# Performance work log

Hardware: AMD Instinct MI355X
Metric: run time of the kernel (lower is better)

## Reference

```python
import math, functools
import jax, jax.numpy as jnp
from jax import lax

D_MODEL = 2048
BATCH = 4
SEQ = 2048
DEPTH = 1
DEC_BATCH = 32
DEC_SEQ = 1
PAST_LEN = 8192

HEAD_DIM = 64
C_MIX = D_MODEL
N_ATT_HEADS = C_MIX // (2 * HEAD_DIM)
N_RW_HEADS = C_MIX // (2 * HEAD_DIM)
C_ATT = N_ATT_HEADS * HEAD_DIM
C_RW = N_RW_HEADS * HEAD_DIM
DIL_WINDOWS = (128, 512, 2048)
DIL_RATES = (1, 4, 16)
MAX_WINDOW = max(DIL_WINDOWS)
Q_BLOCK = 128
ATT_SCALE = HEAD_DIM ** -0.5
W_LORA = 64
A_LORA = 64
G_LORA = 160
C_SHIFT = 3 * C_RW + W_LORA + A_LORA + G_LORA
C_IN = 3 * C_ATT + C_SHIFT
D_FF = 256 * ((8 * D_MODEL // 3 + 255) // 256)
CONV_W = 3
NORM_EPS = 1e-6
LNX_EPS = HEAD_DIM * 1e-5


def rms_norm(x, g, eps=NORM_EPS):
    xf = x.astype(jnp.float32)
    y = xf * lax.rsqrt(jnp.mean(xf * xf, axis=-1, keepdims=True) + eps)
    return (y * g.astype(jnp.float32)).astype(x.dtype)


def _softmax_av(s, vals, spec):
    m = jnp.max(s, axis=-1, keepdims=True)
    e = jnp.exp(s - m)
    den = jnp.sum(e, axis=-1, keepdims=True)
    o = jnp.einsum(spec, e / den, vals.astype(jnp.float32))
    return o, (m + jnp.log(den))[..., 0]


def _mix_branches(outs, lses):
    wts = jax.nn.softmax(jnp.stack(lses, 0), axis=0)
    return jnp.einsum('nbth,nbthe->bthe', wts, jnp.stack(outs, 0))


def _dilated_branch_prompt(q, k, v, rate, n_back):
    B, S, H, E = q.shape
    L = S // rate
    qb = math.gcd(L, Q_BLOCK)
    nblk = L // qb
    qr = q.reshape(B, nblk, qb, rate, H, E)
    pad = ((0, 0), (n_back, 0), (0, 0), (0, 0), (0, 0))
    kp = jnp.pad(k.reshape(B, L, rate, H, E), pad)
    vp = jnp.pad(v.reshape(B, L, rate, H, E), pad)
    idx = jnp.arange(nblk)[:, None] * qb + jnp.arange(qb + n_back)[None, :]
    kb = kp[:, idx]
    vb = vp[:, idx]
    s = jnp.einsum('bnqrhe,bnkrhe->bnrhqk', qr, kb, preferred_element_type=jnp.float32) * ATT_SCALE
    i = jnp.arange(qb)[:, None]
    c = jnp.arange(qb + n_back)[None, :]
    blk = jnp.arange(nblk)[:, None, None]
    mask = (c >= i) & (c <= i + n_back) & (blk * qb + c >= n_back)
    s = jnp.where(mask[None, :, None, None], s, -jnp.inf)
    o, lse = _softmax_av(s, vb, 'bnrhqk,bnkrhe->bnqrhe')
    o = o.reshape(B, S, H, E)
    lse = lse.transpose(0, 1, 4, 2, 3).reshape(B, S, H)
    return o, lse


def dilated_attention_prompt(q, k, v):
    outs, lses = [], []
    for win, rate in zip(DIL_WINDOWS, DIL_RATES):
        o, lse = _dilated_branch_prompt(q, k, v, rate, win // rate)
        outs.append(o)
        lses.append(lse)
    return _mix_branches(outs, lses).astype(q.dtype)


def dilated_attention_sample(q, k, v, k_cache, v_cache):
    T = q.shape[1]
    W = k_cache.shape[1]
    k_all = jnp.concatenate([k_cache.astype(k.dtype), k], axis=1)
    v_all = jnp.concatenate([v_cache.astype(v.dtype), v], axis=1)
    outs, lses = [], []
    for win, rate in zip(DIL_WINDOWS, DIL_RATES):
        n_back = win // rate
        idx = W + jnp.arange(T)[:, None] - rate * jnp.arange(n_back + 1)[None, :]
        valid = idx >= 0
        idx = jnp.maximum(idx, 0)
        kg = k_all[:, idx]
        vg = v_all[:, idx]
        s = jnp.einsum('bthe,btkhe->bhtk', q, kg, preferred_element_type=jnp.float32) * ATT_SCALE
        s = jnp.where(valid[None, None], s, -jnp.inf)
        o, lse = _softmax_av(s, vg, 'bhtk,btkhe->bthe')
        outs.append(o)
        lses.append(lse.transpose(0, 2, 1))
    return _mix_branches(outs, lses).astype(q.dtype)


def rwkv7_group(cols, prev_cols, wkv0, rw_mu, rw_w0, rw_w_up, rw_a0, rw_a_up, rw_g_up,
                rw_k_k, rw_k_a, rw_r_k, rw_lnx_w, rw_lnx_b):
    f32 = jnp.float32
    B, T, _ = cols.shape
    H, E = N_RW_HEADS, HEAD_DIM
    shifted = jnp.concatenate([prev_cols.astype(cols.dtype), cols[:, :-1]], axis=1)
    xs = cols + rw_mu * (shifted - cols)
    r, k, v, wd, ad, gd = jnp.split(
        xs, [C_RW, 2 * C_RW, 3 * C_RW, 3 * C_RW + W_LORA, 3 * C_RW + W_LORA + A_LORA], axis=-1)
    w = -jax.nn.softplus(-(rw_w0 + jnp.tanh(wd) @ rw_w_up).astype(f32)) - 0.5
    decay = jnp.exp(-jnp.exp(w)).reshape(B, T, H, E)
    a = jax.nn.sigmoid((rw_a0 + ad @ rw_a_up).astype(f32)).reshape(B, T, H, E)
    g = jax.nn.sigmoid(gd) @ rw_g_up
    hs = lambda t: t.astype(f32).reshape(B, T, H, E)
    kh, rh, vh = hs(k), hs(r), hs(v)
    kk = kh * rw_k_k.astype(f32).reshape(H, E)
    kk = kk / jnp.maximum(jnp.linalg.norm(kk, axis=-1, keepdims=True), 1e-12)
    k_eff = kh * (1.0 + (a - 1.0) * rw_k_a.astype(f32).reshape(H, E))
    a_vec = -kk
    b_vec = kk * a

    def step(S, inp):
        rt, wt, kt, vt, at, bt = inp
        sa = jnp.einsum('bhij,bhj->bhi', S, at)
        S = S * wt[:, :, None, :] + sa[..., None] * bt[:, :, None, :] + vt[..., None] * kt[:, :, None, :]
        return S, jnp.einsum('bhij,bhj->bhi', S, rt)

    tm = lambda t: jnp.moveaxis(t, 1, 0)
    S_T, ys = lax.scan(step, wkv0.astype(f32), (tm(rh), tm(decay), tm(k_eff), tm(vh), tm(a_vec), tm(b_vec)))
    y = jnp.moveaxis(ys, 0, 1)
    mean = jnp.mean(y, axis=-1, keepdims=True)
    var = jnp.mean(jnp.square(y - mean), axis=-1, keepdims=True)
    yn = (y - mean) * lax.rsqrt(var + LNX_EPS) * rw_lnx_w.astype(f32).reshape(H, E) + rw_lnx_b.astype(f32).reshape(H, E)
    bonus = jnp.sum(rh * k_eff * rw_r_k.astype(f32).reshape(H, E), axis=-1, keepdims=True) * vh
    out = (yn + bonus).reshape(B, T, C_RW).astype(cols.dtype) * g
    return out, cols[:, -1:], S_T


def decoder_layer(x, attend, rw_prev, wkv0, ffn_prev, norm_mix_g, w_in, att_out_g, rw_mu, rw_w0, rw_w_up,
                  rw_a0, rw_a_up, rw_g_up, rw_k_k, rw_k_a, rw_r_k, rw_lnx_w, rw_lnx_b, w_o,
                  norm_ffn_g, ffn_w_up, ffn_conv_w, ffn_conv_b, ffn_w_down):
    B, T, _ = x.shape
    H, E = N_ATT_HEADS, HEAD_DIM
    h = rms_norm(x, norm_mix_g)
    p = h @ w_in
    q = p[..., :C_ATT].reshape(B, T, H, E)
    k = p[..., C_ATT:2 * C_ATT].reshape(B, T, H, E)
    v = p[..., 2 * C_ATT:3 * C_ATT].reshape(B, T, H, E)
    o_att = attend(q, k, v)
    o_att = rms_norm(o_att, att_out_g.reshape(H, E)).reshape(B, T, C_ATT)
    o_rw, rw_last, wkv_T = rwkv7_group(p[..., 3 * C_ATT:], rw_prev, wkv0, rw_mu, rw_w0, rw_w_up, rw_a0,
                                       rw_a_up, rw_g_up, rw_k_k, rw_k_a, rw_r_k, rw_lnx_w, rw_lnx_b)
    x = x + jnp.concatenate([o_att, o_rw], axis=-1) @ w_o
    h2 = rms_norm(x, norm_ffn_g)
    u = h2 @ ffn_w_up
    up = jnp.concatenate([ffn_prev.astype(u.dtype), u], axis=1)
    c = ffn_conv_b + sum(ffn_conv_w[j] * up[:, j:j + T] for j in range(CONV_W))
    gate, val = jnp.split(c, 2, axis=-1)
    x = x + (jax.nn.silu(gate) * val) @ ffn_w_down
    return x, k, v, rw_last, wkv_T, up[:, -(CONV_W - 1):]


def setup_inputs(seed: int = 0) -> dict:
    key = jax.random.key(seed)
    ks = jax.random.split(key, 28)
    win_buf = min(MAX_WINDOW, PAST_LEN)
    nrm = lambda kk, shape, scale=1.0: scale * jax.random.normal(kk, shape, jnp.float32)
    L = DEPTH
    return {
        "x_prompt": nrm(ks[0], (BATCH, SEQ, D_MODEL)),
        "x_sample": nrm(ks[1], (DEC_BATCH, DEC_SEQ, D_MODEL)),
        "cache_att_k": nrm(ks[2], (L, DEC_BATCH, win_buf, N_ATT_HEADS, HEAD_DIM)),
        "cache_att_v": nrm(ks[3], (L, DEC_BATCH, win_buf, N_ATT_HEADS, HEAD_DIM)),
        "state_rwkv_shift": nrm(ks[4], (L, DEC_BATCH, 1, C_SHIFT)),
        "state_rwkv_wkv": nrm(ks[5], (L, DEC_BATCH, N_RW_HEADS, HEAD_DIM, HEAD_DIM), 0.3),
        "state_ffn_conv": nrm(ks[6], (L, DEC_BATCH, CONV_W - 1, 2 * D_FF)),
        "norm_mix_g": 1.0 + nrm(ks[7], (L, D_MODEL), 0.02),
        "w_in": nrm(ks[8], (L, D_MODEL, C_IN), D_MODEL ** -0.5),
        "att_out_g": 1.0 + nrm(ks[9], (L, C_ATT), 0.02),
        "rw_mu": jax.random.uniform(ks[10], (L, C_SHIFT), jnp.float32),
        "rw_w0": jax.random.uniform(ks[11], (L, C_RW), jnp.float32, minval=-5.0, maxval=0.0),
        "rw_w_up": nrm(ks[12], (L, W_LORA, C_RW), 0.5 * W_LORA ** -0.5),
        "rw_a0": nrm(ks[13], (L, C_RW), 0.5),
        "rw_a_up": nrm(ks[14], (L, A_LORA, C_RW), A_LORA ** -0.5),
        "rw_g_up": nrm(ks[15], (L, G_LORA, C_RW), G_LORA ** -0.5),
        "rw_k_k": 0.85 + nrm(ks[16], (L, C_RW), 0.05),
        "rw_k_a": 1.0 + nrm(ks[17], (L, C_RW), 0.05),
        "rw_r_k": nrm(ks[18], (L, C_RW), 0.1),
        "rw_lnx_w": 1.0 + nrm(ks[19], (L, C_RW), 0.02),
        "rw_lnx_b": nrm(ks[20], (L, C_RW), 0.02),
        "w_o": nrm(ks[21], (L, C_MIX, D_MODEL), C_MIX ** -0.5),
        "norm_ffn_g": 1.0 + nrm(ks[22], (L, D_MODEL), 0.02),
        "ffn_w_up": nrm(ks[23], (L, D_MODEL, 2 * D_FF), D_MODEL ** -0.5),
        "ffn_conv_w": nrm(ks[24], (L, CONV_W, 2 * D_FF), CONV_W ** -0.5),
        "ffn_conv_b": nrm(ks[25], (L, 2 * D_FF), 0.02),
        "ffn_w_down": nrm(ks[26], (L, D_FF, D_MODEL), D_FF ** -0.5),
        "norm_final_g": 1.0 + nrm(ks[27], (D_MODEL,), 0.02),
    }


def reference(x_prompt, x_sample, cache_att_k, cache_att_v, state_rwkv_shift, state_rwkv_wkv, state_ffn_conv,
              norm_mix_g, w_in, att_out_g, rw_mu, rw_w0, rw_w_up, rw_a0, rw_a_up, rw_g_up, rw_k_k, rw_k_a,
              rw_r_k, rw_lnx_w, rw_lnx_b, w_o, norm_ffn_g, ffn_w_up, ffn_conv_w, ffn_conv_b, ffn_w_down,
              norm_final_g):
    B, S, _ = x_prompt.shape
    win_p = min(MAX_WINDOW, S)
    rw_prev_p = jnp.zeros((B, 1, C_SHIFT), x_prompt.dtype)
    wkv_p0 = jnp.zeros((B, N_RW_HEADS, HEAD_DIM, HEAD_DIM), jnp.float32)
    ffn_prev_p = jnp.zeros((B, CONV_W - 1, 2 * D_FF), x_prompt.dtype)
    xp, xs = x_prompt, x_sample
    pk, pv, prw, pwkv, pffn = [], [], [], [], []
    sk, sv, srw, swkv, sffn = [], [], [], [], []
    for l in range(DEPTH):
        lp = dict(norm_mix_g=norm_mix_g[l], w_in=w_in[l], att_out_g=att_out_g[l], rw_mu=rw_mu[l],
                  rw_w0=rw_w0[l], rw_w_up=rw_w_up[l], rw_a0=rw_a0[l], rw_a_up=rw_a_up[l], rw_g_up=rw_g_up[l],
                  rw_k_k=rw_k_k[l], rw_k_a=rw_k_a[l], rw_r_k=rw_r_k[l], rw_lnx_w=rw_lnx_w[l],
                  rw_lnx_b=rw_lnx_b[l], w_o=w_o[l], norm_ffn_g=norm_ffn_g[l], ffn_w_up=ffn_w_up[l],
                  ffn_conv_w=ffn_conv_w[l], ffn_conv_b=ffn_conv_b[l], ffn_w_down=ffn_w_down[l])
        xp, kp_, vp_, rwp, wkvp, ffp = decoder_layer(xp, dilated_attention_prompt, rw_prev_p, wkv_p0,
# ... rest of the reference not shown
```

## Files before the change

### kernel.hip

```cpp
#include <hip/hip_runtime.h>
#include <hip/hip_cooperative_groups.h>
#include <cstdio>
#include <cstdint>
#include <cstring>
namespace cg = cooperative_groups;

#define DI __device__ __forceinline__
#define LAS __attribute__((address_space(3)))
typedef unsigned short bf16_t;
typedef short bf16x8 __attribute__((ext_vector_type(8)));
typedef float f32x4 __attribute__((ext_vector_type(4)));
typedef float f32x16 __attribute__((ext_vector_type(16)));
typedef unsigned u32x4 __attribute__((ext_vector_type(4)));
typedef unsigned u32x2 __attribute__((ext_vector_type(2)));

constexpr int D = 2048, MP = 8192, MS = 32, MT = 8224, MPAD = 8448, SEQ = 2048;
constexpr int CIN = 6432, NIN = 6656, CSH = 3360, FF2 = 11264, FF = 5632;
constexpr int NLO = 3072, KLO = 384;
constexpr int NS = 16, SEGL = 128, TB = 8;
constexpr int NTHREADS = 512, NWAVES = 8;
constexpr int LDS_BYTES = 131072 + 16384;

constexpr size_t O_YP = 0;
constexpr size_t O_YS = O_YP + (size_t)MP * D;
// ... 195 lines not shown
    _Pragma("unroll") for (int ai = 0; ai < 2; ++ai) _Pragma("unroll") for (int m = 0; m < 4; ++m) { const int row = row0 + ai * 128 + m * 16; \
    _Pragma("unroll") for (int bj = 0; bj < 2; ++bj) _Pragma("unroll") for (int n = 0; n < 2; ++n) { const int col = col0 + bj * 128 + n * 16; const f32x4 v = acc[ai][bj][m][n] * rs[ai][m];

struct EpiIn {
    bf16_t *Qb, *Kb, *Vb; bf16_t* RW; float* out;
    DI void operator()(const AccT& acc, const pg8::Unit& u, int wr, int wc, int fr, int fq) const {
        const int reg = u.pn < 4 ? 0 : (u.pn < 8 ? 1 : (u.pn < 12 ? 2 : 3));
        EPI_LOOP_BEGIN
            if (row < MT) {
                if (reg == 0) {
                    constexpr float QS_ = 0.125f * 1.44269504088896f;
                    u32x2 w; w.x = cvt_pk(v[0] * QS_, v[1] * QS_); w.y = cvt_pk(v[2] * QS_, v[3] * QS_);
                    *(u32x2*)(row < MP ? Qb + hm64(row, col >> 6) + (col & 63) : Qb + (size_t)row * 1024 + col) = w;
                } else if (reg == 1 || reg == 2) {
                    const int c = col - (reg == 1 ? 1024 : 2048);
                    float* o = row < MP ? out + (reg == 1 ? O_PK : O_PV) + (size_t)row * 1024 + c : out + (reg == 1 ? O_SK : O_SV) + (size_t)(row - MP) * 1024 + c;
                    *(f32x4*)o = v;
                    if (row < MP) { u32x2 w; w.x = cvt_pk(v[0], v[1]); w.y = cvt_pk(v[2], v[3]);
                        *(u32x2*)((reg == 1 ? Kb : Vb) + hm64(row, c >> 6) + (c & 63)) = w; }
                } else {
                    const int c = col - 3072;
                    if (c < CSH) {
                        { u32x2 w; w.x = cvt_pk(v[0], v[1]); w.y = cvt_pk(v[2], v[3]); *(u32x2*)(RW + (size_t)row * CSH + c) = w; }
                        if (row >= MP) *(f32x4*)(out + O_SRW + (size_t)(row - MP) * CSH + c) = v;
                        else if ((row & (SEQ - 1)) == SEQ - 1) *(f32x4*)(out + O_PRW + (size_t)(row >> 11) * CSH + c) = v;
                    }
                }
            }
        EPI_LOOP_END
    }
};
struct EpiBf {
    bf16_t* C; int ldc;
    DI void operator()(const AccT& acc, const pg8::Unit& u, int wr, int wc, int fr, int fq) const {
        const int row0 = u.pm * 256 + wr * 64 + fr, col0 = u.pn * 256 + wc * 32 + 4 * fq;
#pragma unroll
        for (int ai = 0; ai < 2; ++ai)
#pragma unroll
            for (int m = 0; m < 4; ++m) { const int row = row0 + ai * 128 + m * 16;
#pragma unroll
                for (int bj = 0; bj < 2; ++bj)
#pragma unroll
                    for (int n = 0; n < 2; ++n) { const int col = col0 + bj * 128 + n * 16; const f32x4 v = acc[ai][bj][m][n];
                        u32x2 w; w.x = cvt_pk(v[0], v[1]); w.y = cvt_pk(v[2], v[3]);
                        *(u32x2*)(C + (size_t)row * ldc + col) = w; }
                asm volatile("" ::: "memory");
            }
    }
};
struct EpiWo {
    const float *xp; const float* gf; float* X1; bf16_t* H; float* RSS;
    DI void operator()(const AccT& acc, const pg8::Unit& u, int wr, int wc, int fr, int fq) const {
        const int row0 = u.pm * 256 + wr * 64 + fr, col0 = u.pn * 256 + wc * 32 + 4 * fq;
#pragma unroll
        for (int ai = 0; ai < 2; ++ai)
#pragma unroll
            for (int m = 0; m < 4; ++m) {
                const int row = row0 + ai * 128 + m * 16; float ss = 0.f;
#pragma unroll
                for (int bj = 0; bj < 2; ++bj)
#pragma unroll
                    for (int n = 0; n < 2; ++n) {
                        const int col = col0 + bj * 128 + n * 16;
                        const f32x4 x1 = *(const f32x4*)(xp + (size_t)row * D + col) + acc[ai][bj][m][n];
                        *(f32x4*)(X1 + (size_t)row * D + col) = x1;
                        const f32x4 gg = *(const f32x4*)(gf + col);
                        u32x2 w; w.x = cvt_pk(x1[0] * gg[0], x1[1] * gg[1]); w.y = cvt_pk(x1[2] * gg[2], x1[3] * gg[3]);
                        *(u32x2*)(H + (size_t)row * D + col) = w;
                        ss += (x1[0] * x1[0] + x1[1] * x1[1]) + (x1[2] * x1[2] + x1[3] * x1[3]);
                    }
                ss += __shfl_xor(ss, 16); ss += __shfl_xor(ss, 32);
                if (fq == 0) atomic_add_f32(RSS + row, ss);
            }
    }
};
#define DPP_MOV(v, ctrl) __int_as_float(__builtin_amdgcn_update_dpp(0, __float_as_int(v), (ctrl), 0xf, 0xf, false))
#define DPP_SHR(oldv, v, ctrl) __int_as_float(__builtin_amdgcn_update_dpp(__float_as_int(oldv), __float_as_int(v), (ctrl), 0xf, 0xf, false))
struct EpiUpF {
    bf16_t* ACT; float* out; const float* RSS; const float* cw; const float* cb; float* EDGE; LAS float* xch;
    DI void operator()(const AccT& acc, const pg8::Unit& u, int wr, int wc, int fr, int fq) const {
        const int wave = wr * 4 + wc, row0 = u.pm * 256 + wr * 64 + fr, f0 = u.pn * 128 + wc * 32 + 4 * fq;
#define UPF_RS(ai_, m_) rsqrtf(RSS[row0 + (ai_) * 128 + (m_) * 16] * (1.f / D) + 1e-6f)
        if (fr >= 14) {
#pragma unroll
            for (int ai = 0; ai < 2; ++ai)
#pragma unroll
                for (int bj = 0; bj < 2; ++bj)
#pragma unroll
                    for (int n = 0; n < 2; ++n)
                        *(LAS f32x4*)(xch + wave * 256 + ((((ai * 2 + (fr - 14)) * 2 + bj) * 2 + n) * 4 + fq) * 4) = acc[ai][bj][3][n] * UPF_RS(ai, 3);
        }
        asm volatile("s_waitcnt lgkmcnt(0)" ::: "memory"); __builtin_amdgcn_s_barrier(); asm volatile("" ::: "memory");
        __builtin_amdgcn_s_barrier(); asm volatile("" ::: "memory");
        const bool prompt = u.pm < MP / 256;
#pragma unroll
        for (int n = 0; n < 2; ++n) {
            const int f = f0 + 16 * n;
            asm volatile("" ::: "memory");
            const f32x4 w0g = *(const f32x4*)(cw + f), w1g = *(const f32x4*)(cw + FF2 + f), w2g = *(const f32x4*)(cw + 2 * FF2 + f), bg = *(const f32x4*)(cb + f);
#pragma unroll
            for (int ai = 0; ai < 2; ++ai) {
                const bool have = (wr == 1) || (ai == 1);
                const int nbw = wr == 1 ? wave - 4 : wave + 4, nai = wr == 1 ? ai : 0;
                f32x4 pg = {0.f, 0.f, 0.f, 0.f}, pv = {0.f, 0.f, 0.f, 0.f};
                if (have && fr >= 14) {
                    pg = *(const LAS f32x4*)(xch + nbw * 256 + ((((nai * 2 + (fr - 14)) * 2 + 0) * 2 + n) * 4 + fq) * 4);
                    pv = *(const LAS f32x4*)(xch + nbw * 256 + ((((nai * 2 + (fr - 14)) * 2 + 1) * 2 + n) * 4 + fq) * 4);
                }
#pragma unroll
                for (int m = 0; m < 4; ++m) {
                    const int row = row0 + ai * 128 + m * 16;
                    const float rsm = UPF_RS(ai, m);
                    const f32x4 g = acc[ai][0][m][n] * rsm, v = acc[ai][1][m][n] * rsm;
                    float o[4];
#pragma unroll
                    for (int e = 0; e < 4; ++e) {
                        const float g1 = DPP_SHR(DPP_MOV(pg[e], 0x121), g[e], 0x111), g2 = DPP_SHR(DPP_MOV(pg[e], 0x122), g[e], 0x112);
                        const float cg = bg[e] + w0g[e] * g2 + w1g[e] * g1 + w2g[e] * g[e];
                        o[e] = cg * __builtin_amdgcn_rcpf(1.f + __expf(-cg));
                    }
                    {
                        const f32x4 w0v = *(const f32x4*)(cw + FF + f), w1v = *(const f32x4*)(cw + FF2 + FF + f), w2v = *(const f32x4*)(cw + 2 * FF2 + FF + f), bv = *(const f32x4*)(cb + FF + f);
#pragma unroll
                        for (int e = 0; e < 4; ++e) {
                            const float v1 = DPP_SHR(DPP_MOV(pv[e], 0x121), v[e], 0x111), v2 = DPP_SHR(DPP_MOV(pv[e], 0x122), v[e], 0x112);
                            o[e] *= bv[e] + w0v[e] * v2 + w1v[e] * v1 + w2v[e] * v[e];
                        }
                        asm volatile("" ::: "memory");
                    }
                    const int tr = wr * 64 + ai * 128 + m * 16 + fr;
                    if (prompt) {
                        u32x2 w; w.x = cvt_pk(o[0], o[1]); w.y = cvt_pk(o[2], o[3]);
                        *(u32x2*)((char*)ACT + ((unsigned)row * (unsigned)FF + (unsigned)f) * 2u) = w;
                    }
                    if (prompt ? (tr < 2 || tr >= 254) : tr < MS) {
                        const int er = prompt ? u.pm * 4 + (tr < 2 ? tr : tr - 252) : 128 + tr;
                        float* ed = (float*)((char*)EDGE + ((unsigned)er * (unsigned)FF2 + (unsigned)f) * 4u);
                        *(f32x4*)ed = g; *(f32x4*)(ed + FF) = v;
                    }
                    pg = g; pv = v;
                }
            }
        }
    }
#undef UPF_RS
};
#ifndef MK_P11_SCALE
#define MK_P11_SCALE 1.0f
#endif
struct EpiDn {
    float* X1;
    DI void operator()(const AccT& acc, const pg8::Unit& u, int wr, int wc, int fr, int fq) const {
        EPI_LOOP_BEGIN
            if (row < MT) { float* p = X1 + (size_t)row * D + col; *(f32x4*)p = *(const f32x4*)p + v * MK_P11_SCALE; }
        EPI_LOOP_END
    }
};

template <bool UPPERM = false>
DI void transpose_item(const float* W, int K, int N, bf16_t* WT, int ldt, float* scr, int item, int lane) {
    const int nblk = N / 32, kb = item / nblk, nb = item % nblk, k0 = 64 * kb, n0 = 32 * nb;
    const int d0 = UPPERM ? (((n0 < FF ? n0 : n0 - FF) >> 7) * 256 + (n0 < FF ? 0 : 128) + ((n0 < FF ? n0 : n0 - FF) & 127)) : n0;
    {
        f32x4 v[8];
#pragma unroll
        for (int i = 0; i < 8; ++i) v[i] = *(const f32x4*)(W + (size_t)(k0 + 8 * i + (lane >> 3)) * N + n0 + 4 * (lane & 7));
#pragma unroll
        for (int i = 0; i < 8; ++i) { float* d = scr + (8 * i + (lane >> 3)) * 33 + 4 * (lane & 7); d[0] = v[i].x; d[1] = v[i].y; d[2] = v[i].z; d[3] = v[i].w; }
    }
    __builtin_amdgcn_fence(__ATOMIC_RELEASE, "wavefront"); asm volatile("s_waitcnt lgkmcnt(0)" ::: "memory");
    const int c = lane & 7;
#pragma unroll
    for (int j = 0; j < 4; ++j) { const int n = (lane >> 3) + 8 * j; const float* s = scr + (8 * c) * 33 + n;
        u32x4 o; o.x = pk2(s[0 * 33], s[1 * 33]); o.y = pk2(s[2 * 33], s[3 * 33]); o.z = pk2(s[4 * 33], s[5 * 33]); o.w = pk2(s[6 * 33], s[7 * 33]);
        *(u32x4*)(WT + (size_t)(d0 + n) * ldt + k0 + 8 * c) = o; }
    asm volatile("s_waitcnt lgkmcnt(0)" ::: "memory");
}
DI void rms_row_bf16(const float* xrow, const float* g, bf16_t* orow, int lane) {
    const f32x4* xr = (const f32x4*)xrow + lane; const f32x4* gr = (const f32x4*)g + lane;
    f32x4 v[8]; float s = 0.f;
#pragma unroll
    for (int j = 0; j < 8; ++j) { v[j] = xr[64 * j]; s += (v[j].x * v[j].x + v[j].y * v[j].y) + (v[j].z * v[j].z + v[j].w * v[j].w); }
    const float rstd = rsqrtf(wave_sum(s) * (1.f / D) + 1e-6f);
    u32x2* o8 = (u32x2*)orow + lane;
#pragma unroll
    for (int j = 0; j < 8; ++j) { const f32x4 gg = gr[64 * j]; u32x2 w; w.x = pk2(v[j].x * rstd * gg.x, v[j].y * rstd * gg.y); w.y = pk2(v[j].z * rstd * gg.z, v[j].w * rstd * gg.w); o8[64 * j] = w; }
}
DI void rms_row_f32(const float* xrow, const float* g, float* orow, int lane) {
    const f32x4* xr = (const f32x4*)xrow + lane; const f32x4* gr = (const f32x4*)g + lane;
    f32x4 v[8]; float s = 0.f;
#pragma unroll
    for (int j = 0; j < 8; ++j) { v[j] = xr[64 * j]; s += (v[j].x * v[j].x + v[j].y * v[j].y) + (v[j].z * v[j].z + v[j].w * v[j].w); }
    const float rstd = rsqrtf(wave_sum(s) * (1.f / D) + 1e-6f);
    f32x4* o = (f32x4*)orow + lane;
#pragma unroll
    for (int j = 0; j < 8; ++j) { const f32x4 gg = gr[64 * j]; o[64 * j] = v[j] * rstd * gg; }
}
DI void zero_row_bf16(bf16_t* orow, int ncols, int lane) {
    for (int c = lane * 8; c < ncols; c += 512) *(u32x4*)(orow + c) = (u32x4){0u, 0u, 0u, 0u};
}

DI void phase_prologue(const Args& a, unsigned char* lds, int gw, int ngw, int lane, int wave) {
    unsigned char* ws = a.ws;
    float* scr = (float*)(lds + wave * 16384);
    bf16_t* Win = (bf16_t*)(ws + WS_WIN); bf16_t* Wlo = (bf16_t*)(ws + WS_WLO);
    constexpr int IT_IN = (D / 64) * (CIN / 32);
    for (int it = gw; it < IT_IN; it += ngw) transpose_item(a.in[I_WIN], D, CIN, Win, D, scr, it, lane);
    for (int r = CIN + gw; r < NIN; r += ngw) zero_row_bf16(Win + (size_t)r * D, D, lane);
    {
        const int gt = gw * 64 + lane, ngt = ngw * 64;
        for (int i = gt; i < NLO * KLO; i += ngt) {
            const int n = i / KLO, k = i % KLO; float v = 0.f;
            if (n < 1024) { if (k < 64) v = a.in[I_WUP][k * 1024 + n]; }
            else if (n < 2048) { if (k >= 64 && k < 128) v = a.in[I_AUP][(k - 64) * 1024 + (n - 1024)]; }
            else { if (k >= 128 && k < 288) v = a.in[I_GUP][(k - 128) * 1024 + (n - 2048)]; }
            Wlo[i] = (bf16_t)bf_rne(v);
        }
    }
    { float* RSS = (float*)(ws + WS_RSS); for (int i = gw * 64 + lane; i < MPAD; i += ngw * 64) RSS[i] = 0.f; }
    bf16_t* H = (bf16_t*)(ws + WS_H);
    for (int m = gw; m < MPAD; m += ngw) {
        if (m < MT) rms_row_bf16(m < MP ? a.in[I_XP] + (size_t)m * D : a.in[I_XS] + (size_t)(m - MP) * D, a.in[I_NMG], H + (size_t)m * D, lane);
        else zero_row_bf16(H + (size_t)m * D, D, lane);
    }
}


DI void convert_wo_wup(const Args& a, unsigned char* lds, int wi, int nw, int wave, int lane) {
    float* scr = (float*)(lds + wave * 16384);
    constexpr int IT_O = (D / 64) * (D / 32), IT_UP = (D / 64) * (FF2 / 32);
    for (int it = wi; it < IT_O + IT_UP; it += nw) {
        if (it < IT_O) transpose_item(a.in[I_WO], D, D, (bf16_t*)(a.ws + WS_WO), D, scr, it, lane);
        else transpose_item<true>(a.in[I_FUP], D, FF2, (bf16_t*)(a.ws + WS_WUP), D, scr, it - IT_O, lane);
    }
}
DI void convert_wdn(const Args& a, unsigned char* lds, int wi, int nw, int wave, int lane) {
    float* scr = (float*)(lds + wave * 16384);
    constexpr int IT_DN = (FF / 64) * (D / 32);
    for (int it = wi; it < IT_DN; it += nw) transpose_item(a.in[I_FDN], FF, D, (bf16_t*)(a.ws + WS_WDN), FF, scr, it, lane);
}

DI float rw_prev_val(const Args& a, const bf16_t* RW, int m, int j) {
    if (m < MP) return (m & (SEQ - 1)) == 0 ? 0.f : bf2f(RW[(size_t)(m - 1) * CSH + j]);
    return a.in[I_SSH][(size_t)(m - MP) * CSH + j];
}
DI void lora_input_row(const Args& a, int m, int lane) {
    bf16_t* ALO = (bf16_t*)(a.ws + WS_ALO) + (size_t)m * KLO;
    if (m >= MT) { for (int c = lane; c < KLO; c += 64) ALO[c] = 0; return; }
    const bf16_t* RW = (const bf16_t*)(a.ws + WS_RW);
    const bf16_t* cur = RW + (size_t)m * CSH;
    for (int c = lane; c < KLO; c += 64) {
        float v = 0.f;
        if (c < 288) {
            const int j = 3072 + c; const float x = bf2f(cur[j]), p = rw_prev_val(a, RW, m, j); const float xs = x + a.in[I_MU][j] * (p - x);
            v = c < 64 ? 1.f - 2.f * __builtin_amdgcn_rcpf(1.f + __expf(2.f * xs)) : (c < 128 ? xs : __builtin_amdgcn_rcpf(1.f + __expf(-xs)));
        }
        ALO[c] = (bf16_t)bf_rne(v);
    }
}

DI int crow(int reg, int h) { return (reg & 3) + 8 * (reg >> 2) + 4 * h; }
typedef short s16x4 __attribute__((ext_vector_type(4)));
constexpr int VPITCH = 192;
DI void attn_prompt_unit(const Args& a, unsigned char* lds, int unit, int wave, int lane) {
    const bf16_t* Qb = (const bf16_t*)(a.ws + WS_QB); const bf16_t* Kb = (const bf16_t*)(a.ws + WS_KB); const bf16_t* Vb = (const bf16_t*)(a.ws + WS_VB);
    bf16_t* PO = (bf16_t*)(a.ws + WS_PART); float* PML = (float*)(a.ws + WS_PML);
    LAS unsigned char* img = (LAS unsigned char*)lds + wave * (32 * VPITCH);
    const int blk = unit & 63, br = (unit >> 6) % 3, bh = unit / 192, b = bh >> 4, h = bh & 15;
    const int rate = br == 0 ? 1 : (br == 1 ? 4 : 16), L = SEQ / rate, bpc = L / 32;
    const int rho = blk / bpc, l0 = (blk % bpc) * 32;
    const int r = lane & 31, hh = lane >> 5;
    const int mq = b * SEQ + rho + rate * (l0 + r);
    bf16x8 qf[4];
#pragma unroll
    for (int ks = 0; ks < 4; ++ks) qf[ks] = *(const bf16x8*)(Qb + ((size_t)bh * SEQ + rho + rate * (l0 + r)) * 64 + ks * 16 + 8 * hh);
    f32x16 o0, o1;
#pragma unroll
    for (int i = 0; i < 16; ++i) { o0[i] = 0.f; o1[i] = 0.f; }
    float mrun = -1e30f, lrun = 0.f;
    const int lq = l0 + r;
    const int c0 = l0 >= 128 ? 0 : (128 - l0) >> 5;
    const bf16_t* kbase = Kb + ((size_t)bh * SEQ + rho) * 64 + 8 * hh;
    const bf16_t* vbase = Vb + ((size_t)bh * SEQ + rho) * 64 + 8 * (lane & 7);
    bf16x8 kreg[4]; u32x4 vreg[4];
#define AT_PREFETCH(ch_) do { const int lk0_ = l0 - 128 + 32 * (ch_); \
        _Pragma("unroll") for (int ks = 0; ks < 4; ++ks) kreg[ks] = *(const bf16x8*)(kbase + (size_t)(rate * (lk0_ + r)) * 64 + ks * 16); \
        _Pragma("unroll") for (int i = 0; i < 4; ++i) vreg[i] = *(const u32x4*)(vbase + (size_t)(rate * (lk0_ + 8 * i + (lane >> 3))) * 64); } while (0)
    AT_PREFETCH(c0);
    const int i16 = lane & 15, tq = i16 >> 2, tp = i16 & 3, g16 = (lane >> 4) & 1;
    const unsigned troff = (unsigned)((4 * hh + tq) * VPITCH + g16 * 32 + 8 * tp);
    for (int ch = c0; ch < 5; ++ch) {
        const int lk0 = l0 - 128 + 32 * ch;
        bf16x8 kf[4];
#pragma unroll
        for (int ks = 0; ks < 4; ++ks) kf[ks] = kreg[ks];
#pragma unroll
        for (int i = 0; i < 4; ++i) *(LAS u32x4*)(img + (8 * i + (lane >> 3)) * VPITCH + 16 * (lane & 7)) = vreg[i];
        if (ch + 1 < 5) AT_PREFETCH(ch + 1);
        f32x16 st;
#pragma unroll
        for (int i = 0; i < 16; ++i) st[i] = 0.f;
#pragma unroll
        for (int ks = 0; ks < 4; ++ks) st = __builtin_amdgcn_mfma_f32_32x32x16_bf16(kf[ks], qf[ks], st, 0, 0, 0);
        float cmax = -1e30f;
        if (ch == 0 || ch == 4) {
#pragma unroll
            for (int i = 0; i < 16; ++i) { const int lk = lk0 + crow(i, hh); const bool ok = (lk <= lq) && (lk >= lq - 128); st[i] = ok ? st[i] : -1e30f; }
// ... 289 lines not shown
#pragma unroll
            for (int kk = 0; kk < 16; ++kk) {
                const float af = Ssh[(16 * ib + l16) * 65 + 4 * kk + lq];
                const float b0 = Psh[(4 * kk + lq) * 64 + 16 * jb0 + l16], b1 = Psh[(4 * kk + lq) * 64 + 16 * (jb0 + 1) + l16];
                n0 = __builtin_amdgcn_mfma_f32_16x16x4f32(af, b0, n0, 0, 0, 0);
                n1 = __builtin_amdgcn_mfma_f32_16x16x4f32(af, b1, n1, 0, 0, 0);
            }
        }
        WG_BAR_LDS();
        S0 = n0; S1 = n1;
    }
    float* so = a.out + O_PWKV + (size_t)chain * 4096;
#pragma unroll
    for (int i = 0; i < 4; ++i) { const int row = 16 * ib + 4 * lq + i; so[row * 64 + 16 * jb0 + l16] = S0[i]; so[row * 64 + 16 * (jb0 + 1) + l16] = S1[i]; }
}
DI bf16x8 cvt8(const f32x4 lo, const f32x4 hi) { u32x4 p; p.x = pk2(lo.x, lo.y); p.y = pk2(lo.z, lo.w); p.z = pk2(hi.x, hi.y); p.w = pk2(hi.z, hi.w); return __builtin_bit_cast(bf16x8, p); }
DI void scan_pass3_unit(const Args& a, int unit, int lane) {
    const float* SST = (const float*)(a.ws + WS_SST); const bf16_t* YL = (const bf16_t*)(a.ws + WS_YL); const bf16_t* QS = (const bf16_t*)(a.ws + WS_QS); const bf16_t* GB = (const bf16_t*)(a.ws + WS_GB);
    bf16_t* O = (bf16_t*)(a.ws + WS_O);
    const int sub = unit & 3, pair = unit >> 2, chain = pair / NS, seg = pair % NS, b = chain >> 4, h = chain & 15;
    const int r = lane & 31, hh = lane >> 5;
    const int m = b * SEQ + seg * SEGL + sub * 32 + r;
    f32x16 acc0, acc1;
#pragma unroll
    for (int i = 0; i < 16; ++i) { acc0[i] = 0.f; acc1[i] = 0.f; }
    const bf16_t* qrow = QS + (size_t)m * 1024 + h * 64 + 8 * hh;
    const float* s0 = SST + (size_t)pair * 4096 + (size_t)r * 64 + 8 * hh; const float* s1 = s0 + 32 * 64;
#pragma unroll
    for (int ks = 0; ks < 4; ++ks) {
        const bf16x8 qf = *(const bf16x8*)(qrow + ks * 16);
        const bf16x8 a0 = cvt8(*(const f32x4*)(s0 + ks * 16), *(const f32x4*)(s0 + ks * 16 + 4));
        const bf16x8 a1 = cvt8(*(const f32x4*)(s1 + ks * 16), *(const f32x4*)(s1 + ks * 16 + 4));
        acc0 = __builtin_amdgcn_mfma_f32_32x32x16_bf16(a0, qf, acc0, 0, 0, 0);
        acc1 = __builtin_amdgcn_mfma_f32_32x32x16_bf16(a1, qf, acc1, 0, 0, 0);
    }
    const bf16_t* yl = YL + (size_t)m * 1024 + h * 64 + 4 * hh;
    float y[32]; float sum = 0.f;
#pragma unroll
    for (int rt = 0; rt < 2; ++rt)
#pragma unroll
        for (int g = 0; g < 4; ++g) { const u32x2 yw = *(const u32x2*)(yl + rt * 32 + 8 * g); const f32x4 v = {__uint_as_float(yw.x << 16), __uint_as_float(yw.x & 0xffff0000u), __uint_as_float(yw.y << 16), __uint_as_float(yw.y & 0xffff0000u)};
#pragma unroll
            for (int e = 0; e < 4; ++e) { const float yy = v[e] + (rt == 0 ? acc0[4 * g + e] : acc1[4 * g + e]); y[rt * 16 + 4 * g + e] = yy; sum += yy; } }
    sum += __shfl_xor(sum, 32);
    const float mean = sum * (1.f / 64.f);
    float vs = 0.f;
#pragma unroll
    for (int e = 0; e < 32; ++e) { y[e] -= mean; vs += y[e] * y[e]; }
    vs += __shfl_xor(vs, 32);
    const float rstd = rsqrtf(vs * (1.f / 64.f) + 64e-5f);
    const bf16_t* gb = GB + ((size_t)m * 16 + h) * 128 + 4 * hh;
    const float* lw = a.in[I_LNW] + h * 64 + 4 * hh; const float* lb = a.in[I_LNB] + h * 64 + 4 * hh;
    bf16_t* orow = O + (size_t)m * D + 1024 + h * 64 + 4 * hh;
#pragma unroll
    for (int rt = 0; rt < 2; ++rt)
#pragma unroll
        for (int g = 0; g < 4; ++g) {
            const int off = rt * 32 + 8 * g;
            const f32x4 w4 = *(const f32x4*)(lw + off), b4 = *(const f32x4*)(lb + off);
            const u32x2 gw = *(const u32x2*)(gb + off), bw = *(const u32x2*)(gb + 64 + off);
            const float gg[4] = {__uint_as_float(gw.x << 16), __uint_as_float(gw.x & 0xffff0000u), __uint_as_float(gw.y << 16), __uint_as_float(gw.y & 0xffff0000u)};
            const float bb[4] = {__uint_as_float(bw.x << 16), __uint_as_float(bw.x & 0xffff0000u), __uint_as_float(bw.y << 16), __uint_as_float(bw.y & 0xffff0000u)};
            float o[4];
#pragma unroll
            for (int e = 0; e < 4; ++e) o[e] = (y[rt * 16 + 4 * g + e] * rstd * w4[e] + b4[e] + bb[e]) * gg[e];
            u32x2 w; w.x = pk2(o[0], o[1]); w.y = pk2(o[2], o[3]);
            *(u32x2*)(orow + off) = w;
        }
}

DI void unpack8(const u32x4 w, float (&u)[8]) {
    u[0] = __uint_as_float(w.x << 16); u[1] = __uint_as_float(w.x & 0xffff0000u); u[2] = __uint_as_float(w.y << 16); u[3] = __uint_as_float(w.y & 0xffff0000u);
    u[4] = __uint_as_float(w.z << 16); u[5] = __uint_as_float(w.z & 0xffff0000u); u[6] = __uint_as_float(w.w << 16); u[7] = __uint_as_float(w.w & 0xffff0000u);
}
constexpr int FIX_ROWS = 28 * 2 + MS + 8;
DI void conv_fix(const Args& a, int idx) {
    const int fg = idx % (FF / 8), ri = idx / (FF / 8), f = fg * 8;
    if (ri >= FIX_ROWS) return;
    const float* EDGE = (const float*)(a.ws + WS_U); bf16_t* ACT = (bf16_t*)(a.ws + WS_ACT);
    const float* cw = a.in[I_FCW]; const float* cb = a.in[I_FCB];
    const float *p0, *p1, *p2; int m;
    if (ri < 56) {
        const int ti = ri >> 1, k = ri & 1, pm = ti + 1 + ti / 7;
        m = pm * 256 + k;
        p0 = EDGE + ((size_t)pm * 4 + k) * FF2;
        p1 = k == 0 ? EDGE + ((size_t)(pm - 1) * 4 + 3) * FF2 : EDGE + ((size_t)pm * 4 + 0) * FF2;
        p2 = k == 0 ? EDGE + ((size_t)(pm - 1) * 4 + 2) * FF2 : EDGE + ((size_t)(pm - 1) * 4 + 3) * FF2;
    } else if (ri >= 56 + MS) {
        const int q = ri - 56 - MS, bb = q >> 1, k = q & 1;
        const float* src = EDGE + ((size_t)(bb * 8 + 7) * 4 + 2 + k) * FF2; float* dst = a.out + O_PFFN + ((size_t)bb * 2 + k) * FF2;
#pragma unroll
        for (int p = 0; p < 2; ++p) { *(f32x4*)(dst + p * FF + f) = *(const f32x4*)(src + p * FF + f); *(f32x4*)(dst + p * FF + f + 4) = *(const f32x4*)(src + p * FF + f + 4); }
        return;
    } else {
        const int b = ri - 56; m = MP + b;
        p0 = EDGE + (size_t)(128 + b) * FF2;
        { float* s1 = a.out + O_SFFN + (size_t)b * 2 * FF2 + FF2;
#pragma unroll
          for (int p = 0; p < 2; ++p) { *(f32x4*)(s1 + p * FF + f) = *(const f32x4*)(p0 + p * FF + f); *(f32x4*)(s1 + p * FF + f + 4) = *(const f32x4*)(p0 + p * FF + f + 4); } }
        p1 = a.in[I_SFFN] + (size_t)b * 2 * FF2 + FF2;
        p2 = a.in[I_SFFN] + (size_t)b * 2 * FF2;
        float* so = a.out + O_SFFN + (size_t)b * 2 * FF2;
#pragma unroll
        for (int p = 0; p < 2; ++p) { *(f32x4*)(so + p * FF + f) = *(const f32x4*)(p1 + p * FF + f); *(f32x4*)(so + p * FF + f + 4) = *(const f32x4*)(p1 + p * FF + f + 4); }
    }
    float c[2][8];
#pragma unroll
    for (int p = 0; p < 2; ++p)
#pragma unroll
        for (int j = 0; j < 8; ++j) { const int col = p * FF + f + j; c[p][j] = cb[col] + cw[col] * p2[col] + cw[FF2 + col] * p1[col] + cw[2 * FF2 + col] * p0[col]; }
    float o[8];
#pragma unroll
    for (int j = 0; j < 8; ++j) o[j] = c[0][j] * __builtin_amdgcn_rcpf(1.f + __expf(-c[0][j])) * c[1][j];
// ... 20 lines not shown
    if (threadIdx.x == 0) (void)xb_add(&bar[XB_XCNT(b.x)], 1u);
    return b;
}
DI void xcd_barrier_complete(unsigned* bar, unsigned x, unsigned& nloc, unsigned& nx) {
    const unsigned G = gridDim.x * gridDim.y * gridDim.z;
    unsigned sum, cnt, mine, sp = 0u;
    for (;;) {
        sum = 0u; cnt = 0u; mine = 0u;
#pragma unroll
        for (unsigned j = 0; j < 16; ++j) { const unsigned c = xb_ld(&bar[XB_XCNT(j)]); sum += c; cnt += (c > 0u) ? 1u : 0u; mine = (j == x) ? c : mine; }
        if (sum == G) break;
        __builtin_amdgcn_s_sleep(1);
        if ((++sp & 255u) == 0u) { if (xb_ld(&bar[XB_TMO])) break; if (sp > XB_SPIN_CAP) { atomicAdd(&bar[XB_TMO], 1u); break; } }
    }
    nloc = mine > 0u ? mine : 1u; nx = cnt > 0u ? cnt : 1u;
}
DI void xcd_barrier(const XcdBarrier& b) {
    asm volatile("s_waitcnt vmcnt(0)" ::: "memory");
    __syncthreads();
    if (threadIdx.x == 0) {
        unsigned* bar = b.bar;
        __builtin_amdgcn_s_waitcnt(0);
        unsigned nloc = b.st[0], nx = b.st[1];
        if (nloc == 0u) { xcd_barrier_complete(bar, b.x, nloc, nx); b.st[0] = nloc; b.st[1] = nx; }
        const unsigned old = xb_add(&bar[XB_XSUB(b.x)], 1u);
        const unsigned gen = old / nloc;
        if (old + 1u == (gen + 1u) * nloc) {
            __builtin_amdgcn_fence(__ATOMIC_RELEASE, "agent");
            asm volatile("s_waitcnt vmcnt(0)" ::: "memory");
            const unsigned og = xb_add(&bar[XB_TOP], 1u);
            const unsigned tg = og / nx;
            if (og + 1u == (tg + 1u) * nx) xb_add(&bar[XB_TOPGEN], 1u);
            else XB_SPIN(xb_ld(&bar[XB_TOPGEN]) == tg, bar);
            __builtin_amdgcn_fence(__ATOMIC_ACQUIRE, "agent");
            xb_add(&bar[XB_XGEN(b.x)], 1u);
            asm volatile("s_waitcnt vmcnt(0)" ::: "memory");
        } else {
            XB_SPIN(xb_ld(&bar[XB_XGEN(b.x)]) == gen, bar);
            __builtin_amdgcn_fence(__ATOMIC_ACQUIRE, "agent");
            asm volatile("s_waitcnt vmcnt(0)" ::: "memory");
        }
    }
    __syncthreads();
}

DI void skinny_unit(const bf16_t* A, int lda, const bf16_t* Bt, int K, int unit, const float* base, int ldb, float* out, int ldo, unsigned char* lds, int wave, int lane,
                    const float* gf = nullptr, bf16_t* H = nullptr, float* RSS = nullptr) {
    float* red = (float*)lds;
    const int n0 = unit * 32, r = lane & 31, hh = lane >> 5, kw = K / 8, kb = wave * kw;
    f32x16 acc;
#pragma unroll
    for (int i = 0; i < 16; ++i) acc[i] = 0.f;
    const bf16_t* ap = A + (size_t)r * lda + kb + 8 * hh; const bf16_t* bp = Bt + (size_t)(n0 + r) * K + kb + 8 * hh;
#pragma unroll 8
    for (int k = 0; k < kw; k += 16) {
        const bf16x8 af = *(const bf16x8*)(ap + k), bf = *(const bf16x8*)(bp + k);
        acc = __builtin_amdgcn_mfma_f32_32x32x16_bf16(af, bf, acc, 0, 0, 0);
    }
#pragma unroll
    for (int i = 0; i < 16; ++i) red[(wave * 16 + i) * 64 + lane] = acc[i];
    __syncthreads();
#pragma unroll
    for (int q = 0; q < 2; ++q) {
        const int o = threadIdx.x + 512 * q, i = o >> 6, ln = o & 63;
        float sum = 0.f;
#pragma unroll
        for (int w = 0; w < 8; ++w) sum += red[(w * 16 + i) * 64 + ln];
        const int row = crow(i, ln >> 5), col = n0 + (ln & 31);
        const float x1 = base[(size_t)row * ldb + col] + sum * (H ? 1.0f : MK_P11_SCALE);
        out[(size_t)row * ldo + col] = x1;
        if (H) { H[(size_t)row * D + col] = (bf16_t)bf_rne(x1 * gf[col]);
            float ss = x1 * x1;
            ss += __shfl_xor(ss, 1); ss += __shfl_xor(ss, 2); ss += __shfl_xor(ss, 4); ss += __shfl_xor(ss, 8); ss += __shfl_xor(ss, 16);
            if ((ln & 31) == 0) atomic_add_f32(RSS + row, ss); }
    }
    __syncthreads();
}

constexpr int NPH = 14;
template <bool COOP>
__global__ void __launch_bounds__(NTHREADS, 2) mk_fwd(Args a) {
    extern __shared__ __attribute__((aligned(16))) unsigned char lds[];
    const int tid = threadIdx.x, lane = tid & 63, wave = __builtin_amdgcn_readfirstlane(tid >> 6);
    const int G = gridDim.x, bid = blockIdx.x, gw = bid * NWAVES + wave, ngw = G * NWAVES;
    unsigned char* ws = a.ws;
    LAS unsigned char* ldsl = (LAS unsigned char*)lds;
#ifndef PHMASK
#define PHMASK 0xffff
#endif
#define IN(k) (((PHMASK >> (k)) & 1) && a.ph_lo <= (k) && (k) < a.ph_hi)
    XcdBarrier xbar; xbar.bar = (unsigned*)(ws + WS_BAR); xbar.x = 0; xbar.st = nullptr;
    if (COOP) {
        volatile LAS unsigned* st = (volatile LAS unsigned*)(ldsl + LDS_BYTES - 16);
        if (tid < 4) st[tid] = 0u;
        __syncthreads();
        xbar = xcd_barrier_post((unsigned*)(ws + WS_BAR), st);
    }
#define SEAM(k) do { if (COOP && IN(k) && IN((k) + 1)) { if (a.ph_hi > 1000) cg::this_grid().sync(); else xcd_barrier(xbar); } } while (0)

    if (IN(0)) phase_prologue(a, lds, gw, ngw, lane, wave);
    SEAM(0);
    if (IN(1)) {
        pg8::Gemm g{(const bf16_t*)(ws + WS_H), (const bf16_t*)(ws + WS_WIN), MPAD, NIN, D}; pg8::StaticOrder S; S.init(MPAD, NIN, G, bid);
        EpiIn E{(bf16_t*)(ws + WS_QB), (bf16_t*)(ws + WS_KB), (bf16_t*)(ws + WS_VB), (bf16_t*)(ws + WS_RW), a.out};
        pg8::gemm_phase<EpiIn>(ldsl, g, S, E);
        {
            const int nu = (MPAD / 256) * (NIN / 256), rem = nu % G, first = rem == 0 ? 0 : rem, nfree = G - first;
            if (bid >= first) convert_wo_wup(a, lds, (bid - first) * NWAVES + wave, nfree * NWAVES, wave, lane);
        }
    }
// ... 107 lines not shown
```

Before: 1.417 ms.

## Batch global loads ahead of use across epilogues and small helper kernels

Several epilogues and helpers now issue their global loads as a group before the arithmetic that uses them. This covers the Wo residual, the down-projection accumulate, the RMS-norm gains, the LoRA token-shift inputs, the GroupNorm weights and the skinny GEMM K-loop. The up-projection epilogue stages the conv taps, biases and per-row rstd in LDS instead of reloading them from global memory per fragment. The Wo epilogue also defers its row-sum shuffles and atomics to the end. Register pressure rises, which could lower occupancy or cause spills.

Measured after the change: 1.376 ms. -2.9%, faster.

```diff
diff --git a/kernel.hip b/kernel.hip
--- a/kernel.hip
+++ b/kernel.hip
@@ -271,26 +271,51 @@
     const float *xp; const float* gf; float* X1; bf16_t* H; float* RSS;
     DI void operator()(const AccT& acc, const pg8::Unit& u, int wr, int wc, int fr, int fq) const {
         const int row0 = u.pm * 256 + wr * 64 + fr, col0 = u.pn * 256 + wc * 32 + 4 * fq;
-#pragma unroll
-        for (int ai = 0; ai < 2; ++ai)
-#pragma unroll
-            for (int m = 0; m < 4; ++m) {
+        f32x4 gg[2][2];
+#pragma unroll
+        for (int bj = 0; bj < 2; ++bj)
+#pragma unroll
+            for (int n = 0; n < 2; ++n) gg[bj][n] = *(const f32x4*)(gf + col0 + bj * 128 + n * 16);
+        float ssr[2][4];
+#pragma unroll
+        for (int aim = 0; aim < 4; ++aim) {
+            const int ai = aim >> 1;
+            f32x4 xr[4][2][2];
+#pragma unroll
+            for (int m = 2 * (aim & 1); m < 2 * (aim & 1) + 2; ++m)
+#pragma unroll
+                for (int bj = 0; bj < 2; ++bj)
+#pragma unroll
+                    for (int n = 0; n < 2; ++n) xr[m][bj][n] = *(const f32x4*)(xp + (size_t)(row0 + ai * 128 + m * 16) * D + col0 + bj * 128 + n * 16);
+            asm volatile("" ::: "memory");
+#pragma unroll
+            for (int m = 2 * (aim & 1); m < 2 * (aim & 1) + 2; ++m) {
                 const int row = row0 + ai * 128 + m * 16; float ss = 0.f;
 #pragma unroll
                 for (int bj = 0; bj < 2; ++bj)
 #pragma unroll
                     for (int n = 0; n < 2; ++n) {
                         const int col = col0 + bj * 128 + n * 16;
-                        const f32x4 x1 = *(const f32x4*)(xp + (size_t)row * D + col) + acc[ai][bj][m][n];
+                        const f32x4 x1 = xr[m][bj][n] + acc[ai][bj][m][n];
                         *(f32x4*)(X1 + (size_t)row * D + col) = x1;
-                        const f32x4 gg = *(const f32x4*)(gf + col);
-                        u32x2 w; w.x = cvt_pk(x1[0] * gg[0], x1[1] * gg[1]); w.y = cvt_pk(x1[2] * gg[2], x1[3] * gg[3]);
+                        u32x2 w; w.x = cvt_pk(x1[0] * gg[bj][n][0], x1[1] * gg[bj][n][1]); w.y = cvt_pk(x1[2] * gg[bj][n][2], x1[3] * gg[bj][n][3]);
                         *(u32x2*)(H + (size_t)row * D + col) = w;
                         ss += (x1[0] * x1[0] + x1[1] * x1[1]) + (x1[2] * x1[2] + x1[3] * x1[3]);
                     }
-                ss += __shfl_xor(ss, 16); ss += __shfl_xor(ss, 32);
-                if (fq == 0) atomic_add_f32(RSS + row, ss);
+                ssr[ai][m] = ss;
             }
+            asm volatile("" ::: "memory");
+        }
+#pragma unroll
+        for (int ai = 0; ai < 2; ++ai)
+#pragma unroll
+            for (int m = 0; m < 4; ++m) { float ss = ssr[ai][m]; ss += __shfl_xor(ss, 16); ss += __shfl_xor(ss, 32); ssr[ai][m] = ss; }
+        if (fq == 0) {
+#pragma unroll
+            for (int ai = 0; ai < 2; ++ai)
+#pragma unroll
+                for (int m = 0; m < 4; ++m) atomic_add_f32(RSS + row0 + ai * 128 + m * 16, ssr[ai][m]);
+        }
     }
 };
 #define DPP_MOV(v, ctrl) __int_as_float(__builtin_amdgcn_update_dpp(0, __float_as_int(v), (ctrl), 0xf, 0xf, false))
@@ -300,6 +325,14 @@
     DI void operator()(const AccT& acc, const pg8::Unit& u, int wr, int wc, int fr, int fq) const {
         const int wave = wr * 4 + wc, row0 = u.pm * 256 + wr * 64 + fr, f0 = u.pn * 128 + wc * 32 + 4 * fq;
 #define UPF_RS(ai_, m_) rsqrtf(RSS[row0 + (ai_) * 128 + (m_) * 16] * (1.f / D) + 1e-6f)
+        LAS float* taps = xch + 2048; LAS float* rstd = xch + 3072;
+        {
+            const int tid = wave * 64 + fq * 16 + fr;
+#pragma unroll
+            for (int q = 0; q < 2; ++q) { const int idx = tid + 512 * q, which = idx >> 7, col = (which >= 4 ? FF : 0) + u.pn * 128 + (idx & 127);
+                taps[idx] = (which & 3) < 3 ? cw[(which & 3) * FF2 + col] : cb[col]; }
+            if (tid < 256) rstd[tid] = rsqrtf(RSS[u.pm * 256 + tid] * (1.f / D) + 1e-6f);
+        }
         if (fr >= 14) {
 #pragma unroll
             for (int ai = 0; ai < 2; ++ai)
@@ -316,7 +349,7 @@
         for (int n = 0; n < 2; ++n) {
             const int f = f0 + 16 * n;
             asm volatile("" ::: "memory");
-            const f32x4 w0g = *(const f32x4*)(cw + f), w1g = *(const f32x4*)(cw + FF2 + f), w2g = *(const f32x4*)(cw + 2 * FF2 + f), bg = *(const f32x4*)(cb + f);
+            const int fl = wc * 32 + 16 * n + 4 * fq;
 #pragma unroll
             for (int ai = 0; ai < 2; ++ai) {
                 const bool have = (wr == 1) || (ai == 1);
@@ -329,21 +362,21 @@
 #pragma unroll
                 for (int m = 0; m < 4; ++m) {
                     const int row = row0 + ai * 128 + m * 16;
-                    const float rsm = UPF_RS(ai, m);
+                    const float rsm = rstd[wr * 64 + ai * 128 + m * 16 + fr];
                     const f32x4 g = acc[ai][0][m][n] * rsm, v = acc[ai][1][m][n] * rsm;
                     float o[4];
+                    asm volatile("" ::: "memory");
 #pragma unroll
                     for (int e = 0; e < 4; ++e) {
                         const float g1 = DPP_SHR(DPP_MOV(pg[e], 0x121), g[e], 0x111), g2 = DPP_SHR(DPP_MOV(pg[e], 0x122), g[e], 0x112);
-                        const float cg = bg[e] + w0g[e] * g2 + w1g[e] * g1 + w2g[e] * g[e];
+                        const float cg = taps[384 + fl + e] + taps[fl + e] * g2 + taps[128 + fl + e] * g1 + taps[256 + fl + e] * g[e];
                         o[e] = cg * __builtin_amdgcn_rcpf(1.f + __expf(-cg));
                     }
                     {
-                        const f32x4 w0v = *(const f32x4*)(cw + FF + f), w1v = *(const f32x4*)(cw + FF2 + FF + f), w2v = *(const f32x4*)(cw + 2 * FF2 + FF + f), bv = *(const f32x4*)(cb + FF + f);
 #pragma unroll
                         for (int e = 0; e < 4; ++e) {
                             const float v1 = DPP_SHR(DPP_MOV(pv[e], 0x121), v[e], 0x111), v2 = DPP_SHR(DPP_MOV(pv[e], 0x122), v[e], 0x112);
-                            o[e] *= bv[e] + w0v[e] * v2 + w1v[e] * v1 + w2v[e] * v[e];
+                            o[e] *= taps[896 + fl + e] + taps[512 + fl + e] * v2 + taps[640 + fl + e] * v1 + taps[768 + fl + e] * v[e];
                         }
                         asm volatile("" ::: "memory");
                     }
@@ -370,9 +403,25 @@
 struct EpiDn {
     float* X1;
     DI void operator()(const AccT& acc, const pg8::Unit& u, int wr, int wc, int fr, int fq) const {
-        EPI_LOOP_BEGIN
-            if (row < MT) { float* p = X1 + (size_t)row * D + col; *(f32x4*)p = *(const f32x4*)p + v * MK_P11_SCALE; }
-        EPI_LOOP_END
+        const int row0 = u.pm * 256 + wr * 64 + fr, col0 = u.pn * 256 + wc * 32 + 4 * fq;
+#pragma unroll
+        for (int ai = 0; ai < 2; ++ai) {
+            f32x4 xr[4][2][2];
+#pragma unroll
+            for (int m = 0; m < 4; ++m)
+#pragma unroll
+                for (int bj = 0; bj < 2; ++bj)
+#pragma unroll
+                    for (int n = 0; n < 2; ++n) xr[m][bj][n] = *(const f32x4*)(X1 + (size_t)(row0 + ai * 128 + m * 16) * D + col0 + bj * 128 + n * 16);
+            asm volatile("" ::: "memory");
+#pragma unroll
+            for (int m = 0; m < 4; ++m)
+#pragma unroll
+                for (int bj = 0; bj < 2; ++bj)
+#pragma unroll
+                    for (int n = 0; n < 2; ++n) *(f32x4*)(X1 + (size_t)(row0 + ai * 128 + m * 16) * D + col0 + bj * 128 + n * 16) = xr[m][bj][n] + acc[ai][bj][m][n] * MK_P11_SCALE;
+            asm volatile("" ::: "memory");
+        }
     }
 };
 
@@ -402,8 +451,11 @@
     for (int j = 0; j < 8; ++j) { v[j] = xr[64 * j]; s += (v[j].x * v[j].x + v[j].y * v[j].y) + (v[j].z * v[j].z + v[j].w * v[j].w); }
     const float rstd = rsqrtf(wave_sum(s) * (1.f / D) + 1e-6f);
     u32x2* o8 = (u32x2*)orow + lane;
-#pragma unroll
-    for (int j = 0; j < 8; ++j) { const f32x4 gg = gr[64 * j]; u32x2 w; w.x = pk2(v[j].x * rstd * gg.x, v[j].y * rstd * gg.y); w.y = pk2(v[j].z * rstd * gg.z, v[j].w * rstd * gg.w); o8[64 * j] = w; }
+    f32x4 ggs[8];
+#pragma unroll
+    for (int j = 0; j < 8; ++j) ggs[j] = gr[64 * j];
+#pragma unroll
+    for (int j = 0; j < 8; ++j) { const f32x4 gg = ggs[j]; u32x2 w; w.x = pk2(v[j].x * rstd * gg.x, v[j].y * rstd * gg.y); w.y = pk2(v[j].z * rstd * gg.z, v[j].w * rstd * gg.w); o8[64 * j] = w; }
 }
 DI void rms_row_f32(const float* xrow, const float* g, float* orow, int lane) {
     const f32x4* xr = (const f32x4*)xrow + lane; const f32x4* gr = (const f32x4*)g + lane;
@@ -412,8 +464,11 @@
     for (int j = 0; j < 8; ++j) { v[j] = xr[64 * j]; s += (v[j].x * v[j].x + v[j].y * v[j].y) + (v[j].z * v[j].z + v[j].w * v[j].w); }
     const float rstd = rsqrtf(wave_sum(s) * (1.f / D) + 1e-6f);
     f32x4* o = (f32x4*)orow + lane;
-#pragma unroll
-    for (int j = 0; j < 8; ++j) { const f32x4 gg = gr[64 * j]; o[64 * j] = v[j] * rstd * gg; }
+    f32x4 ggs[8];
+#pragma unroll
+    for (int j = 0; j < 8; ++j) ggs[j] = gr[64 * j];
+#pragma unroll
+    for (int j = 0; j < 8; ++j) o[64 * j] = v[j] * rstd * ggs[j];
 }
 DI void zero_row_bf16(bf16_t* orow, int ncols, int lane) {
     for (int c = lane * 8; c < ncols; c += 512) *(u32x4*)(orow + c) = (u32x4){0u, 0u, 0u, 0u};
@@ -468,10 +523,18 @@
     if (m >= MT) { for (int c = lane; c < KLO; c += 64) ALO[c] = 0; return; }
     const bf16_t* RW = (const bf16_t*)(a.ws + WS_RW);
     const bf16_t* cur = RW + (size_t)m * CSH;
-    for (int c = lane; c < KLO; c += 64) {
-        float v = 0.f;
-        if (c < 288) {
-            const int j = 3072 + c; const float x = bf2f(cur[j]), p = rw_prev_val(a, RW, m, j); const float xs = x + a.in[I_MU][j] * (p - x);
+    float x[5], p[5], mu[5];
+#pragma unroll
+    for (int i = 0; i < 5; ++i) {
+        const int c = lane + 64 * i; const bool ok = c < 288; const int j = 3072 + (ok ? c : 0);
+        x[i] = bf2f(cur[j]); mu[i] = a.in[I_MU][j];
+        p[i] = m < MP ? ((m & (SEQ - 1)) == 0 ? 0.f : bf2f(RW[(size_t)(m - 1) * CSH + j])) : a.in[I_SSH][(size_t)(m - MP) * CSH + j];
+    }
+#pragma unroll
+    for (int i = 0; i < 6; ++i) {
+        const int c = lane + 64 * i; float v = 0.f;
+        if (i < 5 && c < 288) {
+            const float xs = x[i < 5 ? i : 0] + mu[i < 5 ? i : 0] * (p[i < 5 ? i : 0] - x[i < 5 ? i : 0]);
             v = c < 64 ? 1.f - 2.f * __builtin_amdgcn_rcpf(1.f + __expf(2.f * xs)) : (c < 128 ? xs : __builtin_amdgcn_rcpf(1.f + __expf(-xs)));
         }
         ALO[c] = (bf16_t)bf_rne(v);
@@ -867,13 +930,16 @@
     const bf16_t* gb = GB + ((size_t)m * 16 + h) * 128 + 4 * hh;
     const float* lw = a.in[I_LNW] + h * 64 + 4 * hh; const float* lb = a.in[I_LNB] + h * 64 + 4 * hh;
     bf16_t* orow = O + (size_t)m * D + 1024 + h * 64 + 4 * hh;
+    f32x4 w4s[8], b4s[8]; u32x2 gws[8], bws[8];
+#pragma unroll
+    for (int q = 0; q < 8; ++q) { const int off = (q >> 2) * 32 + 8 * (q & 3); w4s[q] = *(const f32x4*)(lw + off); b4s[q] = *(const f32x4*)(lb + off); gws[q] = *(const u32x2*)(gb + off); bws[q] = *(const u32x2*)(gb + 64 + off); }
 #pragma unroll
     for (int rt = 0; rt < 2; ++rt)
 #pragma unroll
         for (int g = 0; g < 4; ++g) {
             const int off = rt * 32 + 8 * g;
-            const f32x4 w4 = *(const f32x4*)(lw + off), b4 = *(const f32x4*)(lb + off);
-            const u32x2 gw = *(const u32x2*)(gb + off), bw = *(const u32x2*)(gb + 64 + off);
+            const f32x4 w4 = w4s[rt * 4 + g], b4 = b4s[rt * 4 + g];
+            const u32x2 gw = gws[rt * 4 + g], bw = bws[rt * 4 + g];
             const float gg[4] = {__uint_as_float(gw.x << 16), __uint_as_float(gw.x & 0xffff0000u), __uint_as_float(gw.y << 16), __uint_as_float(gw.y & 0xffff0000u)};
             const float bb[4] = {__uint_as_float(bw.x << 16), __uint_as_float(bw.x & 0xffff0000u), __uint_as_float(bw.y << 16), __uint_as_float(bw.y & 0xffff0000u)};
             float o[4];
@@ -1000,10 +1066,12 @@
 #pragma unroll
     for (int i = 0; i < 16; ++i) acc[i] = 0.f;
     const bf16_t* ap = A + (size_t)r * lda + kb + 8 * hh; const bf16_t* bp = Bt + (size_t)(n0 + r) * K + kb + 8 * hh;
-#pragma unroll 8
-    for (int k = 0; k < kw; k += 16) {
-        const bf16x8 af = *(const bf16x8*)(ap + k), bf = *(const bf16x8*)(bp + k);
-        acc = __builtin_amdgcn_mfma_f32_32x32x16_bf16(af, bf, acc, 0, 0, 0);
+    for (int k0 = 0; k0 < kw; k0 += 128) {
+        bf16x8 af[8], bf[8];
+#pragma unroll
+        for (int i = 0; i < 8; ++i) { const int k = k0 + 16 * i < kw ? k0 + 16 * i : 0; af[i] = *(const bf16x8*)(ap + k); bf[i] = *(const bf16x8*)(bp + k); }
+#pragma unroll
+        for (int i = 0; i < 8; ++i) if (k0 + 16 * i < kw) acc = __builtin_amdgcn_mfma_f32_32x32x16_bf16(af[i], bf[i], acc, 0, 0, 0);
     }
 #pragma unroll
     for (int i = 0; i < 16; ++i) red[(wave * 16 + i) * 64 + lane] = acc[i];
```
